# Performance work log

Hardware: AMD Instinct MI355X
Metric: run time of the kernel (lower is better)

The kernel has to match this reference:

```python
import math
import jax, jax.numpy as jnp
from jax import lax

D_MODEL = 1024
BATCH = 16
SEQ = 256
DEPTH = 2
DEC_BATCH = 2
DEC_SEQ = 2048
PAST_LEN = 256

GRID_W = 64
N_MIXERS = 2
N_ATTN_LAYERS = (DEPTH + 1) // 2
N_SSM_LAYERS = DEPTH // 2
N_HEADS = 16
N_KV_HEADS = 4
HEAD_DIM = D_MODEL // N_HEADS
Q_PER_KV = N_HEADS // N_KV_HEADS
QKV_DIM = (N_HEADS + 2 * N_KV_HEADS) * HEAD_DIM
WINDOW = 128
BLOCK = 128
ATTN_SCALE = HEAD_DIM ** -0.5
ROPE_BASE = 10000.0
GROUP_CH = 16
N_GROUPS = D_MODEL // GROUP_CH
STATE_DIM = 64
D_FF = 4 * D_MODEL
N_MOD = 6
RMS_EPS = 1e-6
NEG_INF = -1e30


def _rmsnorm(x, g):
    x32 = x.astype(jnp.float32)
    y = x32 * lax.rsqrt(jnp.mean(x32 * x32, axis=-1, keepdims=True) + RMS_EPS)
    return (y * g.astype(jnp.float32)).astype(x.dtype)


def _modulation(cvec, w_mod, b_mod):
    return jnp.split(jax.nn.silu(cvec) @ w_mod + b_mod, N_MOD, axis=-1)


def _modulate(x, g, shift, scale):
    return _rmsnorm(x, g) * (1 + scale) + shift


def _mlp(h, w1, w2):
    a = jax.nn.relu(h @ w1)
    return (a * a) @ w2


def _split_qkv(qkv):
    b, l = qkv.shape[:2]
    q = qkv[..., :N_HEADS * HEAD_DIM].reshape(b, l, N_HEADS, HEAD_DIM)
    k = qkv[..., N_HEADS * HEAD_DIM:(N_HEADS + N_KV_HEADS) * HEAD_DIM].reshape(b, l, N_KV_HEADS, HEAD_DIM)
    v = qkv[..., (N_HEADS + N_KV_HEADS) * HEAD_DIM:].reshape(b, l, N_KV_HEADS, HEAD_DIM)
    return q, k, v


def _grid_positions(n_tokens):
    rows = n_tokens // GRID_W
    row = jnp.repeat(jnp.arange(rows, dtype=jnp.float32), GRID_W)
    col = jnp.tile(jnp.arange(GRID_W, dtype=jnp.float32), rows)
    return row, col


def _rotate(x, ang):
    cos = jnp.cos(ang)[None, :, None, :].astype(x.dtype)
    sin = jnp.sin(ang)[None, :, None, :].astype(x.dtype)
    x1, x2 = jnp.split(x, 2, axis=-1)
    return jnp.concatenate([x1 * cos - x2 * sin, x1 * sin + x2 * cos], axis=-1)


def _axial_rope(x, row, col):
    n_freq = HEAD_DIM // 4
    freqs = ROPE_BASE ** (-jnp.arange(n_freq, dtype=jnp.float32) / n_freq)
    half = HEAD_DIM // 2
    return jnp.concatenate([_rotate(x[..., :half], row[:, None] * freqs),
                            _rotate(x[..., half:], col[:, None] * freqs)], axis=-1)


def _sink_column(sink, lead_shape):
    s = sink.astype(jnp.float32).reshape((1,) * (len(lead_shape) - 3) + (N_KV_HEADS, Q_PER_KV, 1, 1))
    return jnp.broadcast_to(s, lead_shape + (1,))


def _context_attention(q, k, v, sink):
    b, l = q.shape[:2]
    nb = l // BLOCK
    qb = q.reshape(b, nb, BLOCK, N_KV_HEADS, Q_PER_KV, HEAD_DIM).transpose(1, 0, 2, 3, 4, 5)

    def one_block(q_blk):
        s = jnp.einsum('bqkgd,bckd->bkgqc', q_blk, k).astype(jnp.float32) * ATTN_SCALE
        logits = jnp.concatenate([s, _sink_column(sink, s.shape[:-1])], axis=-1)
        p = jax.nn.softmax(logits, axis=-1)[..., :-1].astype(v.dtype)
        o = jnp.einsum('bkgqc,bckd->bqkgd', p, v)
        return o.reshape(b, BLOCK, N_HEADS * HEAD_DIM)

    out = lax.map(one_block, qb)
    return out.transpose(1, 0, 2, 3).reshape(b, l, N_HEADS * HEAD_DIM)


def _latent_window_attention(q, k, v, k_ctx, v_ctx, sink):
    b, l = q.shape[:2]
    nb = l // BLOCK
    lc = k_ctx.shape[1]
    pad = ((0, 0), (BLOCK, BLOCK), (0, 0), (0, 0))
    kp = jnp.pad(k, pad).reshape(b, nb + 2, BLOCK, N_KV_HEADS, HEAD_DIM)
    vp = jnp.pad(v, pad).reshape(b, nb + 2, BLOCK, N_KV_HEADS, HEAD_DIM)
    kw = jnp.concatenate([kp[:, :-2], kp[:, 1:-1], kp[:, 2:]], axis=2)
    vw = jnp.concatenate([vp[:, :-2], vp[:, 1:-1], vp[:, 2:]], axis=2)
    qb = q.reshape(b, nb, BLOCK, N_KV_HEADS, Q_PER_KV, HEAD_DIM)
    s_win = jnp.einsum('bnqkgd,bnskd->bnkgqs', qb, kw).astype(jnp.float32) * ATTN_SCALE
    s_ctx = jnp.einsum('bnqkgd,bckd->bnkgqc', qb, k_ctx).astype(jnp.float32) * ATTN_SCALE
    r = jnp.arange(BLOCK)[:, None]
    j = jnp.arange(3 * BLOCK)[None, :]
    band = jnp.abs(j - BLOCK - r) <= WINDOW
    kpos = jnp.arange(nb)[:, None] * BLOCK - BLOCK + jnp.arange(3 * BLOCK)[None, :]
    valid = (kpos >= 0) & (kpos < l)
    mask = (band[None, :, :] & valid[:, None, :])[None, :, None, None]
    logits = jnp.concatenate([jnp.where(mask, s_win, NEG_INF), s_ctx,
                              _sink_column(sink, s_ctx.shape[:-1])], axis=-1)
    p = jax.nn.softmax(logits, axis=-1)
    p_win = p[..., :3 * BLOCK].astype(v.dtype)
    p_ctx = p[..., 3 * BLOCK:3 * BLOCK + lc].astype(v.dtype)
    o = (jnp.einsum('bnkgqs,bnskd->bnqkgd', p_win, vw)
         + jnp.einsum('bnkgqc,bckd->bnqkgd', p_ctx, v_ctx))
    return o.reshape(b, l, N_HEADS * HEAD_DIM)


def _complex_affine_combine(left, right):
    ar1, ai1, br1, bi1 = left
    ar2, ai2, br2, bi2 = right
    return (ar1 * ar2 - ai1 * ai2,
            ar1 * ai2 + ai1 * ar2,
            ar2 * br1 - ai2 * bi1 + br2,
            ar2 * bi1 + ai2 * br1 + bi2)


def _ssm_scan(u, lam_re, lam_im, log_dt, b_re, b_im, s0_re, s0_im, reverse):
    lam_re = lam_re.astype(jnp.float32)
    lam_im = lam_im.astype(jnp.float32)
    dt = jnp.exp(log_dt.astype(jnp.float32))[:, None]
    mag = jnp.exp(lam_re * dt)
    ang = lam_im * dt
    ab_re = mag * jnp.cos(ang)
    ab_im = mag * jnp.sin(ang)
    den = lam_re * lam_re + lam_im * lam_im
    num_re = ab_re - 1.0
    num_im = ab_im
    f_re = (num_re * lam_re + num_im * lam_im) / den
    f_im = (num_im * lam_re - num_re * lam_im) / den
    b_re = b_re.astype(jnp.float32)
    b_im = b_im.astype(jnp.float32)
    bb_re = f_re[..., None] * b_re - f_im[..., None] * b_im
    bb_im = f_re[..., None] * b_im + f_im[..., None] * b_re
    bu_re = jnp.einsum('blgc,gpc->blgp', u, bb_re)
    bu_im = jnp.einsum('blgc,gpc->blgp', u, bb_im)
    if reverse:
        bu_re = jnp.flip(bu_re, axis=1)
        bu_im = jnp.flip(bu_im, axis=1)
    s0_re = s0_re.astype(jnp.float32)
    s0_im = s0_im.astype(jnp.float32)
    first_re = ab_re * s0_re - ab_im * s0_im + bu_re[:, 0]
    first_im = ab_re * s0_im + ab_im * s0_re + bu_im[:, 0]
    bu_re = bu_re.at[:, 0].set(first_re)
    bu_im = bu_im.at[:, 0].set(first_im)
    a_re = jnp.broadcast_to(ab_re, bu_re.shape)
    a_im = jnp.broadcast_to(ab_im, bu_im.shape)
    _, _, s_re, s_im = lax.associative_scan(_complex_affine_combine, (a_re, a_im, bu_re, bu_im), axis=1)
    if reverse:
        s_re = jnp.flip(s_re, axis=1)
        s_im = jnp.flip(s_im, axis=1)
    return s_re, s_im


def _bidir_s5(h, s0, lam_re, lam_im, log_dt, b_re, b_im, c_re, c_im, d_skip, w_a, w_b):
    b, l, _ = h.shape
    u = h.astype(jnp.float32).reshape(b, l, N_GROUPS, GROUP_CH)
    y = u * d_skip.astype(jnp.float32).reshape(N_GROUPS, GROUP_CH)
    states = []
    for d in range(2):
        s_re, s_im = _ssm_scan(u, lam_re[d], lam_im[d], log_dt[d], b_re[d], b_im[d],
                               s0[:, d, 0], s0[:, d, 1], reverse=(d == 1))
        y = (y + jnp.einsum('blgp,gcp->blgc', s_re, c_re[d].astype(jnp.float32))
             - jnp.einsum('blgp,gcp->blgc', s_im, c_im[d].astype(jnp.float32)))
        states.append((s_re, s_im))
    y = jax.nn.gelu(y.reshape(b, l, D_MODEL).astype(h.dtype))
    return (y @ w_a) * jax.nn.sigmoid(y @ w_b), states


def setup_inputs(seed: int = 0) -> dict:
    key = jax.random.key(seed)
    ks = jax.random.split(key, 27)

    def nrm(k, shape, scale=1.0):
        return jax.random.normal(k, shape, jnp.float32) * scale

    lam_n = jnp.arange(STATE_DIM, dtype=jnp.float32)
    lam_re = -0.5 + nrm(ks[14], (N_SSM_LAYERS, 2, N_GROUPS, STATE_DIM), 0.01)
    lam_im = math.pi * lam_n + nrm(ks[15], (N_SSM_LAYERS, 2, N_GROUPS, STATE_DIM), 0.01)
    log_dt = jax.random.uniform(ks[16], (N_SSM_LAYERS, 2, N_GROUPS), jnp.float32,
                                math.log(1e-3), math.log(1e-1))
    return {
        "x_prompt": nrm(ks[0], (BATCH, SEQ, D_MODEL)),
        "x_sample": nrm(ks[1], (DEC_BATCH, DEC_SEQ, D_MODEL)),
        "cache_k": nrm(ks[2], (DEC_BATCH, N_ATTN_LAYERS, PAST_LEN, N_KV_HEADS, HEAD_DIM)),
        "cache_v": nrm(ks[3], (DEC_BATCH, N_ATTN_LAYERS, PAST_LEN, N_KV_HEADS, HEAD_DIM)),
        "state_ssm": nrm(ks[4], (DEC_BATCH, N_SSM_LAYERS, 2, 2, N_GROUPS, STATE_DIM), 0.1),
        "c": nrm(ks[5], (DEC_BATCH, D_MODEL)),
        "c_ctx": nrm(ks[6], (D_MODEL,)),
        "norm1_g": 1.0 + nrm(ks[7], (DEPTH, D_MODEL), 0.01),
        "norm2_g": 1.0 + nrm(ks[8], (DEPTH, D_MODEL), 0.01),
        "w_mod": nrm(ks[9], (DEPTH, D_MODEL, N_MOD * D_MODEL), 0.5 * D_MODEL ** -0.5),
        "b_mod": nrm(ks[10], (DEPTH, N_MOD * D_MODEL), 0.01),
        "w_qkv": nrm(ks[11], (N_ATTN_LAYERS, D_MODEL, QKV_DIM), D_MODEL ** -0.5),
        "w_o": nrm(ks[12], (N_ATTN_LAYERS, N_HEADS * HEAD_DIM, D_MODEL), (N_HEADS * HEAD_DIM) ** -0.5),
        "attn_sink": nrm(ks[13], (N_ATTN_LAYERS, N_HEADS), 0.5),
        "ssm_lam_re": lam_re,
        "ssm_lam_im": lam_im,
        "ssm_log_dt": log_dt,
        "ssm_b_re": nrm(ks[17], (N_SSM_LAYERS, 2, N_GROUPS, STATE_DIM, GROUP_CH), (2 * GROUP_CH) ** -0.5),
        "ssm_b_im": nrm(ks[18], (N_SSM_LAYERS, 2, N_GROUPS, STATE_DIM, GROUP_CH), (2 * GROUP_CH) ** -0.5),
        "ssm_c_re": nrm(ks[19], (N_SSM_LAYERS, 2, N_GROUPS, GROUP_CH, STATE_DIM), STATE_DIM ** -0.5),
        "ssm_c_im": nrm(ks[20], (N_SSM_LAYERS, 2, N_GROUPS, GROUP_CH, STATE_DIM), STATE_DIM ** -0.5),
        "ssm_d": nrm(ks[21], (N_SSM_LAYERS, D_MODEL)),
        "glu_w_a": nrm(ks[22], (N_SSM_LAYERS, D_MODEL, D_MODEL), D_MODEL ** -0.5),
        "glu_w_b": nrm(ks[23], (N_SSM_LAYERS, D_MODEL, D_MODEL), D_MODEL ** -0.5),
        "mlp_w1": nrm(ks[24], (DEPTH, D_MODEL, D_FF), D_MODEL ** -0.5),
        "mlp_w2": nrm(ks[25], (DEPTH, D_FF, D_MODEL), D_FF ** -0.5),
        "final_norm_g": 1.0 + nrm(ks[26], (D_MODEL,), 0.01),
    }


def reference(x_prompt, x_sample, cache_k, cache_v, state_ssm, c, c_ctx,
              norm1_g, norm2_g, w_mod, b_mod, w_qkv, w_o, attn_sink,
              ssm_lam_re, ssm_lam_im, ssm_log_dt, ssm_b_re, ssm_b_im, ssm_c_re, ssm_c_im,
              ssm_d, glu_w_a, glu_w_b, mlp_w1, mlp_w2, final_norm_g):
    xp = x_prompt
    xx = x_sample
    bp = xp.shape[0]
    row, col = _grid_positions(xx.shape[1])
    new_k, new_v, new_s = [], [], []
# ... rest of the reference not shown
```

## Files before the change

### kernel.hip

```cpp
#include <hip/hip_runtime.h>
#include <hip/hip_cooperative_groups.h>
#include <cstdio>
#include <cstdint>
namespace cg = cooperative_groups;

#define LAS __attribute__((address_space(3)))
typedef unsigned short bf16_t;
typedef short bf16x8 __attribute__((ext_vector_type(8)));
typedef float f32x4 __attribute__((ext_vector_type(4)));
typedef float f32x16 __attribute__((ext_vector_type(16)));
typedef float f32x2 __attribute__((ext_vector_type(2)));
typedef unsigned u32x4 __attribute__((ext_vector_type(4)));
typedef unsigned u32x2 __attribute__((ext_vector_type(2)));
typedef __bf16 bf16x2v __attribute__((ext_vector_type(2)));
#define DI __device__ __forceinline__

DI unsigned pk2(float a, float b) { f32x2 v = {a, b}; bf16x2v r = __builtin_convertvector(v, bf16x2v); return __builtin_bit_cast(unsigned, r); }
DI float bf2f(unsigned short u) { return __builtin_bit_cast(float, (unsigned)u << 16); }
DI float wave_sum(float v) {
#pragma unroll
    for (int o = 1; o < 64; o <<= 1) v += __shfl_xor(v, o);
    return v;
}

// ... 114 lines not shown
    PG8_BAR;
#undef PG8_SA
#undef PG8_SB
#undef PG8_STAGE
#undef PG8_LDA
#undef PG8_LDB
#undef PG8_MMA
#undef PG8_WAIT_V
#undef PG8_WAIT_L
#undef PG8_BAR
#undef PG8_SCHED
#undef PG8_UA
#undef PG8_UB
}

struct EpiRelu2 {
    static constexpr bool PERM = true;
    bf16_t* O; int ldc;
    __device__ __forceinline__ void operator()(const f32x4 (&acc)[2][2][4][2], const Unit& u, int wr, int wc, int fr, int fq) const {
        const int row0 = u.pm * BM + wr * 64 + fr, col0 = u.pn * BM + wc * 32 + 8 * fq;
#pragma unroll
        for (int ai = 0; ai < 2; ++ai)
#pragma unroll
            for (int m = 0; m < 4; ++m) { bf16_t* rowp = O + (size_t)(row0 + ai * HALF + m * 16) * ldc + col0;
#pragma unroll
                for (int bj = 0; bj < 2; ++bj) { f32x4 v0 = acc[ai][bj][m][0], v1 = acc[ai][bj][m][1];
#pragma unroll
                    for (int j = 0; j < 4; ++j) { const float a = fmaxf(v0[j], 0.f), b = fmaxf(v1[j], 0.f); v0[j] = a * a; v1[j] = b * b; }
                    u32x4 w; w.x = pk2(v0[0], v0[1]); w.y = pk2(v0[2], v0[3]); w.z = pk2(v1[0], v1[1]); w.w = pk2(v1[2], v1[3]);
                    *(u32x4*)(rowp + bj * HALF) = w; } }
    }
};
struct EpiResid {
    static constexpr bool PERM = false;
    const float* res0; const float* res1; float* X; float* P1; const float* gate;
    __device__ __forceinline__ void operator()(const f32x4 (&acc)[2][2][4][2], const Unit& u, int wr, int wc, int fr, int fq) const {
        const int vec = u.pm < 16 ? 0 : (u.pm < 24 ? 1 : 2);
        const float* gv_ = gate + vec * 6144; const float* rs = u.pm < 16 ? res0 : res1;
        const int col0 = u.pn * BM + wc * 32 + 4 * fq;
        f32x4 gv[2][2];
#pragma unroll
        for (int bj = 0; bj < 2; ++bj)
#pragma unroll
            for (int n = 0; n < 2; ++n) gv[bj][n] = *(const f32x4*)(gv_ + col0 + bj * HALF + n * 16);
#pragma unroll
        for (int ai = 0; ai < 2; ++ai)
#pragma unroll
            for (int m = 0; m < 4; ++m) { const size_t off = (size_t)(u.pm * BM + ai * HALF + wr * 64 + m * 16 + fr) * D + col0;
#pragma unroll
                for (int bj = 0; bj < 2; ++bj)
#pragma unroll
                    for (int n = 0; n < 2; ++n) { f32x4 o = gv[bj][n] * acc[ai][bj][m][n]; const size_t e = off + bj * HALF + n * 16;
                        if (u.ks == 0) { o += *(const f32x4*)(rs + e); *(f32x4*)(X + e) = o; } else { *(f32x4*)(P1 + e) = o; } } }
    }
};
struct EpiGlu {
    static constexpr bool PERM = false;
    float* X; const float* gate;
    __device__ __forceinline__ void operator()(const f32x4 (&acc)[2][2][4][2], const Unit& u, int wr, int wc, int fr, int fq) const {
        const int vec = u.pm < 16 ? 0 : (u.pm < 24 ? 1 : 2);
        const float* gv_ = gate + vec * 6144;
        const int col0 = u.pn * HALF + wc * 32 + 4 * fq;
        f32x4 gv[2];
#pragma unroll
        for (int n = 0; n < 2; ++n) gv[n] = *(const f32x4*)(gv_ + col0 + n * 16);
#pragma unroll
        for (int ai = 0; ai < 2; ++ai)
#pragma unroll
            for (int m = 0; m < 4; ++m) { const size_t off = (size_t)(u.pm * BM + ai * HALF + wr * 64 + m * 16 + fr) * D + col0;
#pragma unroll
                for (int n = 0; n < 2; ++n) { const f32x4 a = acc[ai][0][m][n], b = acc[ai][1][m][n]; f32x4 o;
#pragma unroll
                    for (int j = 0; j < 4; ++j) o[j] = a[j] / (1.f + __expf(-b[j]));
                    const size_t e = off + n * 16; *(f32x4*)(X + e) = *(const f32x4*)(X + e) + gv[n] * o; } }
    }
};
struct EpiQkv {
    static constexpr bool PERM = false;
    bf16_t* QB; bf16_t* KB; bf16_t* VT; float* outK; float* outV; const float* ropec; const float* ropes;
    __device__ __forceinline__ void operator()(const f32x4 (&acc)[2][2][4][2], const Unit& u, int wr, int wc, int fr, int fq) const {
        const bool lat = u.pm >= 16;
#pragma unroll
        for (int ai = 0; ai < 2; ++ai)
#pragma unroll
            for (int m = 0; m < 4; ++m) {
                const int row = u.pm * BM + ai * HALF + wr * 64 + m * 16 + fr;
                f32x4 cs = {1.f, 1.f, 1.f, 1.f}, sn = {0.f, 0.f, 0.f, 0.f};
                if (lat && u.pn < 5) { const int tp = row & 2047; cs = *(const f32x4*)(ropec + tp * 32 + (wc & 1) * 16 + 4 * fq); sn = *(const f32x4*)(ropes + tp * 32 + (wc & 1) * 16 + 4 * fq); }
#pragma unroll
                for (int bj = 0; bj < 2; ++bj) {
                    f32x4 x1 = acc[ai][bj][m][0], x2 = acc[ai][bj][m][1];
                    const int cl = bj * HALF + wc * 32 + 4 * fq;
                    if (u.pn < 5) {
                        const f32x4 y1 = x1 * cs - x2 * sn, y2 = x1 * sn + x2 * cs;
                        bf16_t* dst = (u.pn < 4) ? (QB + (size_t)row * D + u.pn * BM + cl) : (KB + (size_t)row * 256 + cl);
                        u32x2 w1, w2; w1.x = pk2(y1[0], y1[1]); w1.y = pk2(y1[2], y1[3]); w2.x = pk2(y2[0], y2[1]); w2.y = pk2(y2[2], y2[3]);
                        *(u32x2*)dst = w1; *(u32x2*)(dst + 16) = w2;
                        if (u.pn == 4 && !lat) { *(f32x4*)(outK + (size_t)row * 256 + cl) = x1; *(f32x4*)(outK + (size_t)row * 256 + cl + 16) = x2; }
                    } else {
#pragma unroll
                        for (int j = 0; j < 4; ++j) { VT[(size_t)(cl + j) * KROWS + row] = (bf16_t)(pk2(x1[j], 0.f) & 0xffffu); VT[(size_t)(cl + 16 + j) * KROWS + row] = (bf16_t)(pk2(x2[j], 0.f) & 0xffffu); }
                        if (!lat) { *(f32x4*)(outV + (size_t)row * 256 + cl) = x1; *(f32x4*)(outV + (size_t)row * 256 + cl + 16) = x2; }
                    }
                }
            }
    }
};
}

DI void transpose_item(const float* W, int K, int N, bf16_t* WT, int k0, int n0, int drow0, LAS float* scr, int lane) {
#pragma unroll 8
    for (int i = 0; i < 32; ++i) { const int kk = 2 * i + (lane >> 5); scr[kk * 33 + (lane & 31)] = W[(size_t)(k0 + kk) * N + n0 + (lane & 31)]; }
    asm volatile("" ::: "memory");
    const int c = lane & 7;
#pragma unroll
    for (int j = 0; j < 4; ++j) { const int n = (lane >> 3) + 8 * j; const LAS float* s = scr + (8 * c) * 33 + n;
        u32x4 o; o.x = pk2(s[0 * 33], s[1 * 33]); o.y = pk2(s[2 * 33], s[3 * 33]); o.z = pk2(s[4 * 33], s[5 * 33]); o.w = pk2(s[6 * 33], s[7 * 33]);
        *(u32x4*)(WT + (size_t)(drow0 + n) * K + k0 + 8 * c) = o; }
    asm volatile("" ::: "memory");
}
DI void transpose_mat(const float* W, int K, int N, bf16_t* WT, int item, LAS float* scr, int lane, int glu  ) {
    const int nblk = N / 32, kb = item / nblk, nb = item % nblk, n0 = 32 * nb;
    int drow0 = n0;
    if (glu) drow0 = 256 * (n0 >> 7) + (n0 & 127) + (glu == 2 ? 128 : 0);
    transpose_item(W, K, N, WT, 64 * kb, n0, drow0, scr, lane);
}

// ... 65 lines not shown
            const int k = 4 * (p & 31) + 2 * (p >> 5);
            ccm[c * 128 + k] = (bf16_t)(pk2(cr, 0.f) & 0xffffu); ccm[c * 128 + k + 1] = (bf16_t)(pk2(-ci, 0.f) & 0xffffu);
        }
    }
}

template <int MODE>
DI void norm_phase(const Params& P, const float* gain, const float* modl, int sh_off, int sc_off) {
    const int tid = threadIdx.x, wid = tid >> 6, lane = tid & 63;
    float* X = (float*)(P.ws + WS_X); const float* P1 = (const float*)(P.ws + WS_P1); bf16_t* HB = (bf16_t*)(P.ws + WS_HB);
    for (int row = blockIdx.x * 8 + wid; row < T; row += gridDim.x * 8) {
        const float* src = (MODE == 0) ? (row < TCTX ? P.in[0] + (size_t)row * D : P.in[1] + (size_t)(row - TCTX) * D) : X + (size_t)row * D;
        f32x4 v[4]; float ss = 0.f;
#pragma unroll
        for (int j = 0; j < 4; ++j) { v[j] = *(const f32x4*)(src + 4 * lane + 256 * j);
            if (MODE >= 2) { v[j] += *(const f32x4*)(P1 + (size_t)row * D + 4 * lane + 256 * j); if (MODE == 2) *(f32x4*)(X + (size_t)row * D + 4 * lane + 256 * j) = v[j]; }
            ss += (v[j][0] * v[j][0] + v[j][1] * v[j][1]) + (v[j][2] * v[j][2] + v[j][3] * v[j][3]); }
        const float rinv = rsqrtf(wave_sum(ss) * (1.f / D) + 1e-6f);
        if (MODE == 3) {
#pragma unroll
            for (int j = 0; j < 4; ++j) { const f32x4 g = *(const f32x4*)(gain + 4 * lane + 256 * j); *(f32x4*)(P.out + (size_t)row * D + 4 * lane + 256 * j) = v[j] * rinv * g; }
        } else {
            const int vec = row < TCTX ? 0 : (row < TCTX + LLAT ? 1 : 2); const float* mv = modl + vec * 6144;
#pragma unroll
            for (int j = 0; j < 4; ++j) { const int c = 4 * lane + 256 * j; const f32x4 g = *(const f32x4*)(gain + c), sc = *(const f32x4*)(mv + sc_off + c), sh = *(const f32x4*)(mv + sh_off + c);
                const f32x4 h = (v[j] * rinv * g) * (sc + 1.f) + sh; u32x2 w; w.x = pk2(h[0], h[1]); w.y = pk2(h[2], h[3]); *(u32x2*)(HB + (size_t)row * D + c) = w; }
        }
    }
}

DI void attn_phase(const Params& P, LAS unsigned char* lds) {
    const int tid = threadIdx.x, wid = tid >> 6, lane = tid & 63, r = lane & 15, g4 = lane >> 4;
    const bf16_t* QB = (const bf16_t*)(P.ws + WS_QB); const bf16_t* KB = (const bf16_t*)(P.ws + WS_KB); const bf16_t* VT = (const bf16_t*)(P.ws + WS_VT); bf16_t* OB = (bf16_t*)(P.ws + WS_OB);
    const float LOG2E = 1.44269504089f, SC = 0.125f * 1.44269504089f;
    const int lrow = tid >> 3, lch = tid & 7;
    for (int u = blockIdx.x; u < 1024; u += gridDim.x) {
        int h, tok0, win0, nwin, ctx0, ipos0; bool lat;
        if (u < 512) { const int b = u >> 5; h = (u >> 1) & 15; const int n = u & 1; tok0 = 256 * b + 128 * n; win0 = 0; nwin = 0; ctx0 = 256 * b; lat = false; ipos0 = 0; }
        else { const int v = u - 512, b = v >> 8; h = (v >> 4) & 15; const int n = v & 15; const int tb = TCTX + LLAT * b; tok0 = tb + 128 * n;
            const int j0 = (128 * n - 128) < 0 ? 0 : (128 * n - 128), j1 = (128 * n + 256) > LLAT ? LLAT : (128 * n + 256);
            win0 = tb + j0; nwin = (j1 - j0) >> 6; ctx0 = T + 256 * b; lat = true; ipos0 = 128 * n - j0; }
        const int kvh = h >> 2, ntile = nwin + 4;
        const bf16_t* qp = QB + (size_t)(tok0 + 16 * wid + r) * D + h * 64 + 8 * g4;
        const bf16x8 qb0 = *(const bf16x8*)qp, qb1 = *(const bf16x8*)(qp + 32);
        float m_run = P.in[13][h] * LOG2E, l_run = (g4 == 0) ? 1.f : 0.f;
        f32x4 o[4];
#pragma unroll
        for (int dt = 0; dt < 4; ++dt) o[dt] = (f32x4){0.f, 0.f, 0.f, 0.f};
        const int iq = ipos0 + 16 * wid + r;
        u32x4 kreg, vreg;
        { const int tk = (0 < nwin) ? win0 : ctx0;
          kreg = *(const u32x4*)(KB + (size_t)(tk + lrow) * 256 + kvh * 64 + lch * 8); vreg = *(const u32x4*)(VT + (size_t)(kvh * 64 + lrow) * KROWS + tk + lch * 8); }
        *(LAS u32x4*)(lds + lrow * 144 + lch * 16) = kreg; *(LAS u32x4*)(lds + 9216 + lrow * 144 + lch * 16) = vreg;
        __syncthreads();
        for (int t = 0; t < ntile; ++t) {
            LAS unsigned char* Kb = lds + (t & 1) * 18432; LAS unsigned char* Vb = Kb + 9216;
            if (t + 1 < ntile) { const int tk = (t + 1 < nwin) ? win0 + 64 * (t + 1) : ctx0 + 64 * (t + 1 - nwin);
                kreg = *(const u32x4*)(KB + (size_t)(tk + lrow) * 256 + kvh * 64 + lch * 8); vreg = *(const u32x4*)(VT + (size_t)(kvh * 64 + lrow) * KROWS + tk + lch * 8); }
            f32x4 s[4];
#pragma unroll
            for (int kt = 0; kt < 4; ++kt) {
                const bf16x8 a0 = *(const LAS bf16x8*)(Kb + (16 * kt + r) * 144 + g4 * 16), a1 = *(const LAS bf16x8*)(Kb + (16 * kt + r) * 144 + 64 + g4 * 16);
                f32x4 z = {0.f, 0.f, 0.f, 0.f};
                z = __builtin_amdgcn_mfma_f32_16x16x32_bf16(a0, qb0, z, 0, 0, 0);
                s[kt] = __builtin_amdgcn_mfma_f32_16x16x32_bf16(a1, qb1, z, 0, 0, 0);
            }
            const bool masked = lat && (t < nwin);
            float mx = -3.0e38f;
#pragma unroll
            for (int kt = 0; kt < 4; ++kt)
#pragma unroll
                for (int i = 0; i < 4; ++i) { float x = s[kt][i] * SC;
                    if (masked) { const int dj = 64 * t + 16 * kt + 4 * g4 + i - iq; if (dj > 128 || dj < -128) x = -1.0e30f; }
                    s[kt][i] = x; mx = fmaxf(mx, x); }
            mx = fmaxf(mx, __shfl_xor(mx, 16)); mx = fmaxf(mx, __shfl_xor(mx, 32));
            const float mnew = fmaxf(m_run, mx), alpha = exp2f(m_run - mnew); m_run = mnew;
            float ls = 0.f;
#pragma unroll
            for (int kt = 0; kt < 4; ++kt)
#pragma unroll
                for (int i = 0; i < 4; ++i) { const float p = exp2f(s[kt][i] - mnew); s[kt][i] = p; ls += p; }
            l_run = l_run * alpha + ls;
#pragma unroll
            for (int dt = 0; dt < 4; ++dt) o[dt] *= alpha;
            u32x4 pw01, pw23;
            pw01.x = pk2(s[0][0], s[0][1]); pw01.y = pk2(s[0][2], s[0][3]); pw01.z = pk2(s[1][0], s[1][1]); pw01.w = pk2(s[1][2], s[1][3]);
            pw23.x = pk2(s[2][0], s[2][1]); pw23.y = pk2(s[2][2], s[2][3]); pw23.z = pk2(s[3][0], s[3][1]); pw23.w = pk2(s[3][2], s[3][3]);
            const bf16x8 pb01 = __builtin_bit_cast(bf16x8, pw01), pb23 = __builtin_bit_cast(bf16x8, pw23);
#pragma unroll
            for (int dt = 0; dt < 4; ++dt) {
                const LAS unsigned char* vr = Vb + (16 * dt + r) * 144 + g4 * 8;
                u32x4 va; const u32x2 l0 = *(const LAS u32x2*)(vr), h0 = *(const LAS u32x2*)(vr + 32), l1 = *(const LAS u32x2*)(vr + 64), h1 = *(const LAS u32x2*)(vr + 96);
                va.x = l0.x; va.y = l0.y; va.z = h0.x; va.w = h0.y;
                o[dt] = __builtin_amdgcn_mfma_f32_16x16x32_bf16(__builtin_bit_cast(bf16x8, va), pb01, o[dt], 0, 0, 0);
                va.x = l1.x; va.y = l1.y; va.z = h1.x; va.w = h1.y;
                o[dt] = __builtin_amdgcn_mfma_f32_16x16x32_bf16(__builtin_bit_cast(bf16x8, va), pb23, o[dt], 0, 0, 0);
            }
            if (t + 1 < ntile) { LAS unsigned char* Kn = lds + ((t + 1) & 1) * 18432; *(LAS u32x4*)(Kn + lrow * 144 + lch * 16) = kreg; *(LAS u32x4*)(Kn + 9216 + lrow * 144 + lch * 16) = vreg; }
            __syncthreads();
        }
        float l = l_run; l += __shfl_xor(l, 16); l += __shfl_xor(l, 32);
        const float inv = 1.f / l;
        bf16_t* op = OB + (size_t)(tok0 + 16 * wid + r) * D + h * 64 + 4 * g4;
#pragma unroll
        for (int dt = 0; dt < 4; ++dt) { u32x2 w; w.x = pk2(o[dt][0] * inv, o[dt][1] * inv); w.y = pk2(o[dt][2] * inv, o[dt][3] * inv); *(u32x2*)(op + 16 * dt) = w; }
    }
}

constexpr size_t WS_E = 232 * MiB;
struct SsmItem { int g, k, nchunk, seqX, tokX, tokY; bool lat; };
DI SsmItem ssm_item(int gw) {
    SsmItem it; it.g = gw & 63; const int pi = gw >> 6;
    if (pi < 16) { const int sp = pi >> 1; it.k = pi & 1; it.nchunk = 2; it.seqX = 2 * sp; it.tokX = 512 * sp + 128 * it.k; it.tokY = it.tokX + 256; it.lat = false; }
    else { it.k = pi - 16; it.nchunk = 16; it.seqX = 16; it.tokX = TCTX + 128 * it.k; it.tokY = it.tokX + LLAT; it.lat = true; }
    return it;
}
DI size_t ssm_eidx(int dir, int seq, int chunk, int g) { return ((((size_t)dir * 18 + seq) * 16 + chunk) * 64 + g) * 128; }

#define SSM_SCAN_STEP(i, WRITE_S) { const float nr0 = ar0 * sr0 - ai0 * si0 + acc[0][i], ni0 = ar0 * si0 + ai0 * sr0 + acc[2][i]; \
        const float nr1 = ar1 * sr1 - ai1 * si1 + acc[1][i], ni1 = ar1 * si1 + ai1 * sr1 + acc[3][i]; \
        sr0 = nr0; si0 = ni0; sr1 = nr1; si1 = ni1; \
        if (WRITE_S) { u32x2 w; w.x = pk2(nr0, ni0); w.y = pk2(nr1, ni1); *(LAS u32x2*)(S + (16 * h + (i)) * 272 + p * 8) = w; } }

DI void ssm_pass1(const Params& P) {
    const int tid = threadIdx.x, wid = tid >> 6, lane = tid & 63, p = lane & 31, h = lane >> 5;
    const int gw = wid * gridDim.x + blockIdx.x;
    if (gw >= 2048) return;
    const SsmItem it = ssm_item(gw);
    const bf16_t* HB = (const bf16_t*)(P.ws + WS_HB);
    float* E = (float*)(P.ws + WS_E);
    const int hh = (p >> 2) & 1, ii = 4 * (p >> 3) + (p & 3);
    const bf16_t* ubase = HB + (size_t)((hh ? it.tokY : it.tokX) + ii) * D + 16 * it.g + 8 * h;
    bf16x8 a[8];
#pragma unroll
    for (int t = 0; t < 8; ++t) a[t] = *(const bf16x8*)(ubase + (size_t)(16 * t) * D);
    LAS unsigned char* S = nullptr;
#pragma unroll
    for (int dir = 0; dir < 2; ++dir) {
        const int dg = dir * 64 + it.g;
        const float* ab = (const float*)(P.ws + WS_ABAR) + (size_t)dg * 128;
        const float ar0 = ab[2 * p], ai0 = ab[2 * p + 1], ar1 = ab[2 * (p + 32)], ai1 = ab[2 * (p + 32) + 1];
        bf16x8 bbq[4];
#pragma unroll
        for (int q = 0; q < 4; ++q) bbq[q] = *(const bf16x8*)((const bf16_t*)(P.ws + WS_BBM) + ((size_t)dg * 128 + q * 32 + p) * 16 + 8 * h);
        float sr0 = 0.f, si0 = 0.f, sr1 = 0.f, si1 = 0.f;
#pragma unroll
        for (int tt = 0; tt < 8; ++tt) {
            const int ti = dir ? 7 - tt : tt;
            f32x16 acc[4];
#pragma unroll
            for (int q = 0; q < 4; ++q) { f32x16 z;
#pragma unroll
                for (int i = 0; i < 16; ++i) z[i] = 0.f;
                acc[q] = __builtin_amdgcn_mfma_f32_32x32x16_bf16(a[ti], bbq[q], z, 0, 0, 0); }
            if (dir == 0) {
#pragma unroll
                for (int i = 0; i < 16; ++i) SSM_SCAN_STEP(i, false)
            } else {
#pragma unroll
                for (int i = 15; i >= 0; --i) SSM_SCAN_STEP(i, false)
            }
        }
        float* e = E + ssm_eidx(dir, it.seqX + h, it.k, it.g);
        e[p] = sr0; e[p + 32] = sr1; e[64 + p] = si0; e[64 + p + 32] = si1;
    }
}

template <int DIR>
DI void ssm_dir(const Params& P, const SsmItem& it, LAS unsigned char* S, const bf16x8 (&a)[8], f32x4 (&yacc)[8][2], int lane) {
    const int p = lane & 31, h = lane >> 5, c16 = lane & 15, g4 = lane >> 4;
    const int dg = DIR * 64 + it.g;
    const float* ab = (const float*)(P.ws + WS_ABAR) + (size_t)dg * 128;
    const float ar0 = ab[2 * p], ai0 = ab[2 * p + 1], ar1 = ab[2 * (p + 32)], ai1 = ab[2 * (p + 32) + 1];
    bf16x8 bbq[4], ccb[4];
#pragma unroll
    for (int q = 0; q < 4; ++q) bbq[q] = *(const bf16x8*)((const bf16_t*)(P.ws + WS_BBM) + ((size_t)dg * 128 + q * 32 + p) * 16 + 8 * h);
#pragma unroll
    for (int ks = 0; ks < 4; ++ks) ccb[ks] = *(const bf16x8*)((const bf16_t*)(P.ws + WS_CCM) + ((size_t)dg * 16 + c16) * 128 + 32 * ks + 8 * g4);
    float pr0 = ar0, pi0 = ai0, pr1 = ar1, pi1 = ai1;
#pragma unroll
    for (int q = 0; q < 7; ++q) { const float t0 = pr0 * pr0 - pi0 * pi0, t1 = 2.f * pr0 * pi0, t2 = pr1 * pr1 - pi1 * pi1, t3 = 2.f * pr1 * pi1; pr0 = t0; pi0 = t1; pr1 = t2; pi1 = t3; }
    float sr0 = 0.f, si0 = 0.f, sr1 = 0.f, si1 = 0.f;
    const int seq = it.seqX + h;
    if (it.lat) { const float* s0 = P.in[4] + ((size_t)(h * 2 + DIR) * 2) * 4096 + it.g * 64; sr0 = s0[p]; sr1 = s0[p + 32]; si0 = s0[4096 + p]; si1 = s0[4096 + p + 32]; }
    const float* E = (const float*)(P.ws + WS_E);
    const int nj = DIR ? (it.nchunk - 1 - it.k) : it.k;
    for (int jj = 0; jj < nj; ++jj) {
        const int j = DIR ? (it.nchunk - 1 - jj) : jj;
        const float* e = E + ssm_eidx(DIR, seq, j, it.g);
        const float er0 = e[p], er1 = e[p + 32], ei0 = e[64 + p], ei1 = e[64 + p + 32];
        const float n0 = pr0 * sr0 - pi0 * si0 + er0, m0 = pr0 * si0 + pi0 * sr0 + ei0, n1 = pr1 * sr1 - pi1 * si1 + er1, m1 = pr1 * si1 + pi1 * sr1 + ei1;
        sr0 = n0; si0 = m0; sr1 = n1; si1 = m1;
    }
    bf16_t* YB = (bf16_t*)(P.ws + WS_QB); const bf16_t* HB = (const bf16_t*)(P.ws + WS_HB);
    const float dsk = P.in[21][16 * it.g + c16];
#pragma unroll
    for (int tt = 0; tt < 8; ++tt) {
        const int ti = DIR ? 7 - tt : tt;
        f32x16 acc[4];
#pragma unroll
        for (int q = 0; q < 4; ++q) { f32x16 z;
#pragma unroll
            for (int i = 0; i < 16; ++i) z[i] = 0.f;
            acc[q] = __builtin_amdgcn_mfma_f32_32x32x16_bf16(a[ti], bbq[q], z, 0, 0, 0); }
        if (DIR == 0) {
#pragma unroll
            for (int i = 0; i < 16; ++i) SSM_SCAN_STEP(i, true)
        } else {
#pragma unroll
            for (int i = 15; i >= 0; --i) SSM_SCAN_STEP(i, true)
        }
        asm volatile("" ::: "memory");
#pragma unroll
        for (int mt = 0; mt < 2; ++mt) {
            f32x4 y = DIR ? yacc[ti][mt] : (f32x4){0.f, 0.f, 0.f, 0.f};
#pragma unroll
            for (int ks = 0; ks < 4; ++ks) { const bf16x8 sa = *(const LAS bf16x8*)(S + (16 * mt + c16) * 272 + 64 * ks + 16 * g4);
                y = __builtin_amdgcn_mfma_f32_16x16x32_bf16(sa, ccb[ks], y, 0, 0, 0); }
            if (DIR == 0) yacc[ti][mt] = y;
            else {
                const size_t base = (size_t)((mt ? it.tokY : it.tokX) + 16 * ti + 4 * g4) * D + 16 * it.g + c16;
#pragma unroll
                for (int i = 0; i < 4; ++i) { const float x = y[i] + dsk * bf2f(HB[base + (size_t)i * D]); const float z = 1.5957691216f * (x + 0.044715f * x * x * x);
                    YB[base + (size_t)i * D] = (bf16_t)(pk2(x / (1.f + __expf(-z)), 0.f) & 0xffffu); }
            }
        }
        asm volatile("" ::: "memory");
    }
    if (!it.lat && ((DIR == 0 && it.k == it.nchunk - 1) || (DIR == 1 && it.k == 0))) {
        float* so = P.out + OUT_S + ((size_t)seq * 2 + DIR) * 2 * 4096 + it.g * 64;
        so[p] = sr0; so[p + 32] = sr1; so[4096 + p] = si0; so[4096 + p + 32] = si1; }
}

DI void ssm_pass3(const Params& P, LAS unsigned char* lds) {
    const int tid = threadIdx.x, wid = tid >> 6, lane = tid & 63, p = lane & 31, h = lane >> 5;
    const int gw = wid * gridDim.x + blockIdx.x;
    if (gw >= 2048) return;
    const SsmItem it = ssm_item(gw);
    LAS unsigned char* S = lds + wid * 8704;
    const bf16_t* HB = (const bf16_t*)(P.ws + WS_HB);
    const int hh = (p >> 2) & 1, ii = 4 * (p >> 3) + (p & 3);
    const bf16_t* ubase = HB + (size_t)((hh ? it.tokY : it.tokX) + ii) * D + 16 * it.g + 8 * h;
    bf16x8 a[8];
#pragma unroll
    for (int t = 0; t < 8; ++t) a[t] = *(const bf16x8*)(ubase + (size_t)(16 * t) * D);
    f32x4 yacc[8][2];
    ssm_dir<0>(P, it, S, a, yacc, lane);
    ssm_dir<1>(P, it, S, a, yacc, lane);
}
#undef SSM_SCAN_STEP

#define XB_TMO      128
#define XB_XCNT(j)  (256  + 64 * (j))
#define XB_XSUB(j)  (1280 + 64 * (j))
#define XB_XGEN(j)  (2304 + 64 * (j))
#define XB_TOP      3328
#define XB_TOPGEN   3392
#define XCD_BAR_WORDS 3456
#define XB_SPIN_CAP (1u << 18)
DI unsigned xb_ld(unsigned* p)              { return __hip_atomic_load(p, __ATOMIC_RELAXED, __HIP_MEMORY_SCOPE_AGENT); }
DI unsigned xb_add(unsigned* p, unsigned v) { return __hip_atomic_fetch_add(p, v, __ATOMIC_RELAXED, __HIP_MEMORY_SCOPE_AGENT); }
DI unsigned xb_xcc_id() { return (unsigned)__builtin_amdgcn_s_getreg((3 << 11) | 20) & 0xFu; }
#define XB_SPIN(cond, bar) do { unsigned _sp = 0; while (cond) { __builtin_amdgcn_s_sleep(1); \
    if ((++_sp & 255u) == 0u) { if (xb_ld(&(bar)[XB_TMO])) break; if (_sp > XB_SPIN_CAP) { atomicAdd(&(bar)[XB_TMO], 1u); break; } } } } while (0)
struct XcdBarrier { unsigned* bar; unsigned x; volatile LAS unsigned* st; };
DI XcdBarrier xcd_barrier_post(unsigned* bar, volatile LAS unsigned* st) {
    XcdBarrier b; b.bar = bar; b.x = xb_xcc_id(); b.st = st;
    if (threadIdx.x == 0) (void)xb_add(&bar[XB_XCNT(b.x)], 1u);
    return b;
}
DI void xcd_barrier_complete(unsigned* bar, unsigned x, unsigned& nloc, unsigned& nx) {
    const unsigned G = gridDim.x * gridDim.y * gridDim.z;
    unsigned sum, cnt, mine, sp = 0u;
    for (;;) {
        sum = 0u; cnt = 0u; mine = 0u;
#pragma unroll
        for (unsigned j = 0; j < 16; ++j) { const unsigned c = xb_ld(&bar[XB_XCNT(j)]); sum += c; cnt += (c > 0u) ? 1u : 0u; mine = (j == x) ? c : mine; }
        if (sum == G) break;
        __builtin_amdgcn_s_sleep(1);
        if ((++sp & 255u) == 0u) { if (xb_ld(&bar[XB_TMO])) break; if (sp > XB_SPIN_CAP) { atomicAdd(&bar[XB_TMO], 1u); break; } }
    }
// ... 117 lines not shown
```

Measured before the change: 721.1 us.

## Permute residual/GLU epilogues, prescale Q, skip masked attention tiles, restructure SSM pass

Several unrelated changes at once. The residual and GLU GEMM epilogues switch to the permuted accumulator layout so each lane writes contiguous 8-float columns. The softmax scale and log2e are folded into Q in the QKV epilogue, and the attention loop classifies each latent window tile as fully masked, partially masked or unmasked, skipping fully masked tiles and applying the mask only to partial ones; it also uses the raw exp2 intrinsic. The SSM pass 3 remaps work items to groups for a 256-block grid, preloads the chunk-carry states into unrolled registers, folds the D*x skip term into an MFMA, software-pipelines the per-tile input loads, and uses a shifting register queue instead of an 8x2 array held across directions. These changes trade register pressure and code complexity for less ALU, masking and load-latency cost.

```diff
diff --git a/kernel.hip b/kernel.hip
--- a/kernel.hip
+++ b/kernel.hip
@@ -170,17 +170,17 @@
     }
 };
 struct EpiResid {
-    static constexpr bool PERM = false;
+    static constexpr bool PERM = true;
     const float* res0; const float* res1; float* X; float* P1; const float* gate;
     __device__ __forceinline__ void operator()(const f32x4 (&acc)[2][2][4][2], const Unit& u, int wr, int wc, int fr, int fq) const {
         const int vec = u.pm < 16 ? 0 : (u.pm < 24 ? 1 : 2);
         const float* gv_ = gate + vec * 6144; const float* rs = u.pm < 16 ? res0 : res1;
-        const int col0 = u.pn * BM + wc * 32 + 4 * fq;
+        const int col0 = u.pn * BM + wc * 32 + 8 * fq;
         f32x4 gv[2][2];
 #pragma unroll
         for (int bj = 0; bj < 2; ++bj)
 #pragma unroll
-            for (int n = 0; n < 2; ++n) gv[bj][n] = *(const f32x4*)(gv_ + col0 + bj * HALF + n * 16);
+            for (int n = 0; n < 2; ++n) gv[bj][n] = *(const f32x4*)(gv_ + col0 + bj * HALF + n * 4);
 #pragma unroll
         for (int ai = 0; ai < 2; ++ai)
 #pragma unroll
@@ -188,20 +188,20 @@
 #pragma unroll
                 for (int bj = 0; bj < 2; ++bj)
 #pragma unroll
-                    for (int n = 0; n < 2; ++n) { f32x4 o = gv[bj][n] * acc[ai][bj][m][n]; const size_t e = off + bj * HALF + n * 16;
+                    for (int n = 0; n < 2; ++n) { f32x4 o = gv[bj][n] * acc[ai][bj][m][n]; const size_t e = off + bj * HALF + n * 4;
                         if (u.ks == 0) { o += *(const f32x4*)(rs + e); *(f32x4*)(X + e) = o; } else { *(f32x4*)(P1 + e) = o; } } }
     }
 };
 struct EpiGlu {
-    static constexpr bool PERM = false;
+    static constexpr bool PERM = true;
     float* X; const float* gate;
     __device__ __forceinline__ void operator()(const f32x4 (&acc)[2][2][4][2], const Unit& u, int wr, int wc, int fr, int fq) const {
         const int vec = u.pm < 16 ? 0 : (u.pm < 24 ? 1 : 2);
         const float* gv_ = gate + vec * 6144;
-        const int col0 = u.pn * HALF + wc * 32 + 4 * fq;
+        const int col0 = u.pn * HALF + wc * 32 + 8 * fq;
         f32x4 gv[2];
 #pragma unroll
-        for (int n = 0; n < 2; ++n) gv[n] = *(const f32x4*)(gv_ + col0 + n * 16);
+        for (int n = 0; n < 2; ++n) gv[n] = *(const f32x4*)(gv_ + col0 + n * 4);
 #pragma unroll
         for (int ai = 0; ai < 2; ++ai)
 #pragma unroll
@@ -210,7 +210,7 @@
                 for (int n = 0; n < 2; ++n) { const f32x4 a = acc[ai][0][m][n], b = acc[ai][1][m][n]; f32x4 o;
 #pragma unroll
                     for (int j = 0; j < 4; ++j) o[j] = a[j] / (1.f + __expf(-b[j]));
-                    const size_t e = off + n * 16; *(f32x4*)(X + e) = *(const f32x4*)(X + e) + gv[n] * o; } }
+                    const size_t e = off + n * 4; *(f32x4*)(X + e) = *(const f32x4*)(X + e) + gv[n] * o; } }
     }
 };
 struct EpiQkv {
@@ -230,7 +230,8 @@
                     f32x4 x1 = acc[ai][bj][m][0], x2 = acc[ai][bj][m][1];
                     const int cl = bj * HALF + wc * 32 + 4 * fq;
                     if (u.pn < 5) {
-                        const f32x4 y1 = x1 * cs - x2 * sn, y2 = x1 * sn + x2 * cs;
+                        f32x4 y1 = x1 * cs - x2 * sn, y2 = x1 * sn + x2 * cs;
+                        if (u.pn < 4) { y1 = y1 * (0.125f * 1.44269504089f); y2 = y2 * (0.125f * 1.44269504089f); }
                         bf16_t* dst = (u.pn < 4) ? (QB + (size_t)row * D + u.pn * BM + cl) : (KB + (size_t)row * 256 + cl);
                         u32x2 w1, w2; w1.x = pk2(y1[0], y1[1]); w1.y = pk2(y1[2], y1[3]); w2.x = pk2(y2[0], y2[1]); w2.y = pk2(y2[2], y2[3]);
                         *(u32x2*)dst = w1; *(u32x2*)(dst + 16) = w2;
@@ -362,7 +363,7 @@
 DI void attn_phase(const Params& P, LAS unsigned char* lds) {
     const int tid = threadIdx.x, wid = tid >> 6, lane = tid & 63, r = lane & 15, g4 = lane >> 4;
     const bf16_t* QB = (const bf16_t*)(P.ws + WS_QB); const bf16_t* KB = (const bf16_t*)(P.ws + WS_KB); const bf16_t* VT = (const bf16_t*)(P.ws + WS_VT); bf16_t* OB = (bf16_t*)(P.ws + WS_OB);
-    const float LOG2E = 1.44269504089f, SC = 0.125f * 1.44269504089f;
+    const float LOG2E = 1.44269504089f;
     const int lrow = tid >> 3, lch = tid & 7;
     for (int u = blockIdx.x; u < 1024; u += gridDim.x) {
         int h, tok0, win0, nwin, ctx0, ipos0; bool lat;
@@ -387,6 +388,9 @@
             LAS unsigned char* Kb = lds + (t & 1) * 18432; LAS unsigned char* Vb = Kb + 9216;
             if (t + 1 < ntile) { const int tk = (t + 1 < nwin) ? win0 + 64 * (t + 1) : ctx0 + 64 * (t + 1 - nwin);
                 kreg = *(const u32x4*)(KB + (size_t)(tk + lrow) * 256 + kvh * 64 + lch * 8); vreg = *(const u32x4*)(VT + (size_t)(kvh * 64 + lrow) * KROWS + tk + lch * 8); }
+            int cls = 0;
+            if (lat && t < nwin) { const int iq0 = ipos0 + 16 * wid, dmin = 64 * t - (iq0 + 15), dmax = 64 * t + 63 - iq0; cls = (dmax < -128 || dmin > 128) ? 2 : ((dmin >= -128 && dmax <= 128) ? 0 : 1); }
+            if (cls != 2) {
             f32x4 s[4];
 #pragma unroll
             for (int kt = 0; kt < 4; ++kt) {
@@ -395,21 +399,24 @@
                 z = __builtin_amdgcn_mfma_f32_16x16x32_bf16(a0, qb0, z, 0, 0, 0);
                 s[kt] = __builtin_amdgcn_mfma_f32_16x16x32_bf16(a1, qb1, z, 0, 0, 0);
             }
-            const bool masked = lat && (t < nwin);
             float mx = -3.0e38f;
+            if (cls == 1) {
+#pragma unroll
+                for (int kt = 0; kt < 4; ++kt)
+#pragma unroll
+                    for (int i = 0; i < 4; ++i) { const int dj = 64 * t + 16 * kt + 4 * g4 + i - iq; if (dj > 128 || dj < -128) s[kt][i] = -1.0e30f; }
+            }
 #pragma unroll
             for (int kt = 0; kt < 4; ++kt)
 #pragma unroll
-                for (int i = 0; i < 4; ++i) { float x = s[kt][i] * SC;
-                    if (masked) { const int dj = 64 * t + 16 * kt + 4 * g4 + i - iq; if (dj > 128 || dj < -128) x = -1.0e30f; }
-                    s[kt][i] = x; mx = fmaxf(mx, x); }
+                for (int i = 0; i < 4; ++i) mx = fmaxf(mx, s[kt][i]);
             mx = fmaxf(mx, __shfl_xor(mx, 16)); mx = fmaxf(mx, __shfl_xor(mx, 32));
-            const float mnew = fmaxf(m_run, mx), alpha = exp2f(m_run - mnew); m_run = mnew;
+            const float mnew = fmaxf(m_run, mx), alpha = __builtin_amdgcn_exp2f(m_run - mnew); m_run = mnew;
             float ls = 0.f;
 #pragma unroll
             for (int kt = 0; kt < 4; ++kt)
 #pragma unroll
-                for (int i = 0; i < 4; ++i) { const float p = exp2f(s[kt][i] - mnew); s[kt][i] = p; ls += p; }
+                for (int i = 0; i < 4; ++i) { const float p = __builtin_amdgcn_exp2f(s[kt][i] - mnew); s[kt][i] = p; ls += p; }
             l_run = l_run * alpha + ls;
 #pragma unroll
             for (int dt = 0; dt < 4; ++dt) o[dt] *= alpha;
@@ -426,6 +433,7 @@
                 va.x = l1.x; va.y = l1.y; va.z = h1.x; va.w = h1.y;
                 o[dt] = __builtin_amdgcn_mfma_f32_16x16x32_bf16(__builtin_bit_cast(bf16x8, va), pb23, o[dt], 0, 0, 0);
             }
+            }
             if (t + 1 < ntile) { LAS unsigned char* Kn = lds + ((t + 1) & 1) * 18432; *(LAS u32x4*)(Kn + lrow * 144 + lch * 16) = kreg; *(LAS u32x4*)(Kn + 9216 + lrow * 144 + lch * 16) = vreg; }
             __syncthreads();
         }
@@ -440,7 +448,9 @@
 constexpr size_t WS_E = 232 * MiB;
 struct SsmItem { int g, k, nchunk, seqX, tokX, tokY; bool lat; };
 DI SsmItem ssm_item(int gw) {
-    SsmItem it; it.g = gw & 63; const int pi = gw >> 6;
+    SsmItem it; int pi;
+    if (gridDim.x == 256) { const int bid = gw & 255, wid = gw >> 8; it.g = (bid & 7) * 8 + ((bid >> 3) & 7); pi = wid * 4 + (bid >> 6); }
+    else { it.g = gw & 63; pi = gw >> 6; }
     if (pi < 16) { const int sp = pi >> 1; it.k = pi & 1; it.nchunk = 2; it.seqX = 2 * sp; it.tokX = 512 * sp + 128 * it.k; it.tokY = it.tokX + 256; it.lat = false; }
     else { it.k = pi - 16; it.nchunk = 16; it.seqX = 16; it.tokX = TCTX + 128 * it.k; it.tokY = it.tokX + LLAT; it.lat = true; }
     return it;
@@ -497,7 +507,7 @@
 }
 
 template <int DIR>
-DI void ssm_dir(const Params& P, const SsmItem& it, LAS unsigned char* S, const bf16x8 (&a)[8], f32x4 (&yacc)[8][2], int lane) {
+DI void ssm_dir(const Params& P, const SsmItem& it, LAS unsigned char* S, f32x4 (&st)[8][2], int lane) {
     const int p = lane & 31, h = lane >> 5, c16 = lane & 15, g4 = lane >> 4;
     const int dg = DIR * 64 + it.g;
     const float* ab = (const float*)(P.ws + WS_ABAR) + (size_t)dg * 128;
@@ -507,32 +517,49 @@
     for (int q = 0; q < 4; ++q) bbq[q] = *(const bf16x8*)((const bf16_t*)(P.ws + WS_BBM) + ((size_t)dg * 128 + q * 32 + p) * 16 + 8 * h);
 #pragma unroll
     for (int ks = 0; ks < 4; ++ks) ccb[ks] = *(const bf16x8*)((const bf16_t*)(P.ws + WS_CCM) + ((size_t)dg * 16 + c16) * 128 + 32 * ks + 8 * g4);
-    float pr0 = ar0, pi0 = ai0, pr1 = ar1, pi1 = ai1;
-#pragma unroll
-    for (int q = 0; q < 7; ++q) { const float t0 = pr0 * pr0 - pi0 * pi0, t1 = 2.f * pr0 * pi0, t2 = pr1 * pr1 - pi1 * pi1, t3 = 2.f * pr1 * pi1; pr0 = t0; pi0 = t1; pr1 = t2; pi1 = t3; }
+    const bf16_t* HB = (const bf16_t*)(P.ws + WS_HB);
     float sr0 = 0.f, si0 = 0.f, sr1 = 0.f, si1 = 0.f;
     const int seq = it.seqX + h;
     if (it.lat) { const float* s0 = P.in[4] + ((size_t)(h * 2 + DIR) * 2) * 4096 + it.g * 64; sr0 = s0[p]; sr1 = s0[p + 32]; si0 = s0[4096 + p]; si1 = s0[4096 + p + 32]; }
-    const float* E = (const float*)(P.ws + WS_E);
-    const int nj = DIR ? (it.nchunk - 1 - it.k) : it.k;
-    for (int jj = 0; jj < nj; ++jj) {
-        const int j = DIR ? (it.nchunk - 1 - jj) : jj;
-        const float* e = E + ssm_eidx(DIR, seq, j, it.g);
-        const float er0 = e[p], er1 = e[p + 32], ei0 = e[64 + p], ei1 = e[64 + p + 32];
-        const float n0 = pr0 * sr0 - pi0 * si0 + er0, m0 = pr0 * si0 + pi0 * sr0 + ei0, n1 = pr1 * sr1 - pi1 * si1 + er1, m1 = pr1 * si1 + pi1 * sr1 + ei1;
-        sr0 = n0; si0 = m0; sr1 = n1; si1 = m1;
-    }
-    bf16_t* YB = (bf16_t*)(P.ws + WS_QB); const bf16_t* HB = (const bf16_t*)(P.ws + WS_HB);
-    const float dsk = P.in[21][16 * it.g + c16];
-#pragma unroll
+    {
+        const float* E = (const float*)(P.ws + WS_E);
+        const int nj = DIR ? (it.nchunk - 1 - it.k) : it.k;
+        float er0[15], er1[15], ei0[15], ei1[15];
+#pragma unroll
+        for (int jj = 0; jj < 15; ++jj) { int j = DIR ? (it.nchunk - 1 - jj) : jj; j = j < 0 ? 0 : j; j = j > it.nchunk - 1 ? it.nchunk - 1 : j;
+            const float* e = E + ssm_eidx(DIR, seq, j, it.g); er0[jj] = e[p]; er1[jj] = e[p + 32]; ei0[jj] = e[64 + p]; ei1[jj] = e[64 + p + 32]; }
+        float pr0 = ar0, pi0 = ai0, pr1 = ar1, pi1 = ai1;
+#pragma unroll
+        for (int q = 0; q < 7; ++q) { const float t0 = pr0 * pr0 - pi0 * pi0, t1 = 2.f * pr0 * pi0, t2 = pr1 * pr1 - pi1 * pi1, t3 = 2.f * pr1 * pi1; pr0 = t0; pi0 = t1; pr1 = t2; pi1 = t3; }
+#pragma unroll
+        for (int jj = 0; jj < 15; ++jj) {
+            const float n0 = pr0 * sr0 - pi0 * si0 + er0[jj], m0 = pr0 * si0 + pi0 * sr0 + ei0[jj], n1 = pr1 * sr1 - pi1 * si1 + er1[jj], m1 = pr1 * si1 + pi1 * sr1 + ei1[jj];
+            if (jj < nj) { sr0 = n0; si0 = m0; sr1 = n1; si1 = m1; }
+        }
+    }
+    bf16_t* YB = (bf16_t*)(P.ws + WS_QB);
+    bf16x8 dd;
+    { const float dsk = P.in[21][16 * it.g + c16]; const unsigned short db = (unsigned short)(pk2(dsk, 0.f) & 0xffffu);
+#pragma unroll
+      for (int j = 0; j < 8; ++j) dd[j] = (g4 < 2 && (8 * g4 + j) == c16) ? (short)db : (short)0; }
+    const int hh = (p >> 2) & 1, ii = 4 * (p >> 3) + (p & 3);
+    const bf16_t* ubase = HB + (size_t)((hh ? it.tokY : it.tokX) + ii) * D + 16 * it.g + 8 * h;
+    const bf16_t* uaX = HB + (size_t)(it.tokX + c16) * D + 16 * it.g + 8 * (g4 & 1);
+    const bf16_t* uaY = HB + (size_t)(it.tokY + c16) * D + 16 * it.g + 8 * (g4 & 1);
+    const bf16x8 zero8 = {0, 0, 0, 0, 0, 0, 0, 0};
+    bf16x8 a_n = *(const bf16x8*)(ubase + (size_t)(DIR ? 112 : 0) * D), ux_n = zero8, uy_n = zero8;
+    if (DIR == 0 && g4 < 2) { ux_n = *(const bf16x8*)(uaX); uy_n = *(const bf16x8*)(uaY); }
     for (int tt = 0; tt < 8; ++tt) {
         const int ti = DIR ? 7 - tt : tt;
+        const bf16x8 a = a_n, ux = ux_n, uy = uy_n;
+        if (tt < 7) { const int tn = DIR ? ti - 1 : ti + 1; a_n = *(const bf16x8*)(ubase + (size_t)(16 * tn) * D);
+            if (DIR == 0 && g4 < 2) { ux_n = *(const bf16x8*)(uaX + (size_t)(16 * tn) * D); uy_n = *(const bf16x8*)(uaY + (size_t)(16 * tn) * D); } }
         f32x16 acc[4];
 #pragma unroll
         for (int q = 0; q < 4; ++q) { f32x16 z;
 #pragma unroll
             for (int i = 0; i < 16; ++i) z[i] = 0.f;
-            acc[q] = __builtin_amdgcn_mfma_f32_32x32x16_bf16(a[ti], bbq[q], z, 0, 0, 0); }
+            acc[q] = __builtin_amdgcn_mfma_f32_32x32x16_bf16(a, bbq[q], z, 0, 0, 0); }
         if (DIR == 0) {
 #pragma unroll
             for (int i = 0; i < 16; ++i) SSM_SCAN_STEP(i, true)
@@ -541,21 +568,32 @@
             for (int i = 15; i >= 0; --i) SSM_SCAN_STEP(i, true)
         }
         asm volatile("" ::: "memory");
-#pragma unroll
-        for (int mt = 0; mt < 2; ++mt) {
-            f32x4 y = DIR ? yacc[ti][mt] : (f32x4){0.f, 0.f, 0.f, 0.f};
+        f32x4 y[2];
+        if (DIR) {
+            y[0] = st[0][0]; y[1] = st[0][1];
+#pragma unroll
+            for (int q = 0; q < 7; ++q) { st[q][0] = st[q + 1][0]; st[q][1] = st[q + 1][1]; }
+        } else { y[0] = (f32x4){0.f, 0.f, 0.f, 0.f}; y[1] = y[0];
+            y[0] = __builtin_amdgcn_mfma_f32_16x16x32_bf16(ux, dd, y[0], 0, 0, 0); y[1] = __builtin_amdgcn_mfma_f32_16x16x32_bf16(uy, dd, y[1], 0, 0, 0); }
+#pragma unroll
+        for (int mt = 0; mt < 2; ++mt)
 #pragma unroll
             for (int ks = 0; ks < 4; ++ks) { const bf16x8 sa = *(const LAS bf16x8*)(S + (16 * mt + c16) * 272 + 64 * ks + 16 * g4);
-                y = __builtin_amdgcn_mfma_f32_16x16x32_bf16(sa, ccb[ks], y, 0, 0, 0); }
-            if (DIR == 0) yacc[ti][mt] = y;
-            else {
+                y[mt] = __builtin_amdgcn_mfma_f32_16x16x32_bf16(sa, ccb[ks], y[mt], 0, 0, 0); }
+        asm volatile("" ::: "memory");
+        if (DIR == 0) {
+#pragma unroll
+            for (int q = 7; q > 0; --q) { st[q][0] = st[q - 1][0]; st[q][1] = st[q - 1][1]; }
+            st[0][0] = y[0]; st[0][1] = y[1];
+        } else {
+#pragma unroll
+            for (int mt = 0; mt < 2; ++mt) {
                 const size_t base = (size_t)((mt ? it.tokY : it.tokX) + 16 * ti + 4 * g4) * D + 16 * it.g + c16;
 #pragma unroll
-                for (int i = 0; i < 4; ++i) { const float x = y[i] + dsk * bf2f(HB[base + (size_t)i * D]); const float z = 1.5957691216f * (x + 0.044715f * x * x * x);
-                    YB[base + (size_t)i * D] = (bf16_t)(pk2(x / (1.f + __expf(-z)), 0.f) & 0xffffu); }
+                for (int i = 0; i < 4; ++i) { const float x = y[mt][i]; const float z = 1.5957691216f * (x + 0.044715f * x * x * x);
+                    YB[base + (size_t)i * D] = (bf16_t)(pk2(x * __builtin_amdgcn_rcpf(1.f + __expf(-z)), 0.f) & 0xffffu); }
             }
         }
-        asm volatile("" ::: "memory");
     }
     if (!it.lat && ((DIR == 0 && it.k == it.nchunk - 1) || (DIR == 1 && it.k == 0))) {
         float* so = P.out + OUT_S + ((size_t)seq * 2 + DIR) * 2 * 4096 + it.g * 64;
@@ -563,20 +601,16 @@
 }
 
 DI void ssm_pass3(const Params& P, LAS unsigned char* lds) {
-    const int tid = threadIdx.x, wid = tid >> 6, lane = tid & 63, p = lane & 31, h = lane >> 5;
+    const int tid = threadIdx.x, wid = tid >> 6, lane = tid & 63;
     const int gw = wid * gridDim.x + blockIdx.x;
     if (gw >= 2048) return;
     const SsmItem it = ssm_item(gw);
     LAS unsigned char* S = lds + wid * 8704;
-    const bf16_t* HB = (const bf16_t*)(P.ws + WS_HB);
-    const int hh = (p >> 2) & 1, ii = 4 * (p >> 3) + (p & 3);
-    const bf16_t* ubase = HB + (size_t)((hh ? it.tokY : it.tokX) + ii) * D + 16 * it.g + 8 * h;
-    bf16x8 a[8];
-#pragma unroll
-    for (int t = 0; t < 8; ++t) a[t] = *(const bf16x8*)(ubase + (size_t)(16 * t) * D);
-    f32x4 yacc[8][2];
-    ssm_dir<0>(P, it, S, a, yacc, lane);
-    ssm_dir<1>(P, it, S, a, yacc, lane);
+    f32x4 st[8][2];
+#pragma unroll
+    for (int q = 0; q < 8; ++q) { st[q][0] = (f32x4){0.f, 0.f, 0.f, 0.f}; st[q][1] = st[q][0]; }
+    ssm_dir<0>(P, it, S, st, lane);
+    ssm_dir<1>(P, it, S, st, lane);
 }
 #undef SSM_SCAN_STEP
 
```

Result: faster. 694.0 us (-3.8%).
